# Optimization experiments

Measured on AMD Instinct MI355X. Metric: run time of the kernel, lower is better.

Reference implementation:

```python
"""Hybrid bidirectional encoder layer (macaron SwiGLU + parallel gated token mixers), applied to two request batches with the same weights.

Inputs:
  x_prompt (BATCH, SEQ, D_MODEL), x_sample (DEC_BATCH, DEC_SEQ, D_MODEL), and per-layer weights with a leading DEPTH axis.
Outputs:
  (y_prompt (BATCH, SEQ, D_MODEL), y_sample (DEC_BATCH, DEC_SEQ, D_MODEL))

Layer (sandwich RMSNorm around every sub-layer):
  x += 1/2 * post(SwiGLU_1(pre(x)))
  x += post(W_out[ sig(g_A) * (A(pre(x)) W_A) + sig(g_B) * (B(pre(x)) W_B) ])
  x += 1/2 * post(SwiGLU_2(pre(x)))
  A: LongNet-style dilated sliding-window attention, 3 head groups (window, dilation) in
     {(128,1),(512,4),(2048,16)}, keys gathered by stride on both sides, group outputs mixed by
     their softmax denominators; partial rotary (theta 5e5) on the first quarter of head dims.
  B: 2-D neighbourhood attention on a (ROWS, 64) token grid, min(8,ROWS) x 16 clamped window,
     learned per-head 2-D relative position bias.
"""
import jax, jax.numpy as jnp
from jax import lax

D_MODEL = 1024
BATCH = 2
SEQ = 8192
DEPTH = 1
DEC_BATCH = 2
DEC_SEQ = 16384

HEAD_DIM = 64
DILATED_PAIRS = ((128, 1), (512, 4), (2048, 16))
A_HEADS_PER_GROUP = 4
A_GROUPS = len(DILATED_PAIRS)
A_HEADS = A_HEADS_PER_GROUP * A_GROUPS
A_OUT = A_HEADS_PER_GROUP * HEAD_DIM
B_HEADS = 8
A_WIDTH = A_HEADS * HEAD_DIM
B_WIDTH = B_HEADS * HEAD_DIM
GATE_WIDTH = 2 * D_MODEL
IN_WIDTH = 3 * A_WIDTH + 3 * B_WIDTH + GATE_WIDTH
GRID_W = 64
NA_ROWS = 8
NA_COLS = 16
ROPE_THETA = 500000.0
ROT_DIM = HEAD_DIM // 4
D_FF = 2816
RMS_EPS = 1e-6
NEG = -1e30


def rms_norm(x, g):
    xf = x.astype(jnp.float32)
    y = xf * lax.rsqrt(jnp.mean(xf * xf, axis=-1, keepdims=True) + RMS_EPS)
    return (y * g.astype(jnp.float32)).astype(x.dtype)


def swiglu(h, w_gate, w_up, w_down):
    return (jax.nn.silu(h @ w_gate) * (h @ w_up)) @ w_down


def partial_rotary(x):
    S = x.shape[1]
    half = ROT_DIM // 2
    inv_freq = ROPE_THETA ** (-jnp.arange(0, ROT_DIM, 2, dtype=jnp.float32) / ROT_DIM)
    ang = jnp.arange(S, dtype=jnp.float32)[:, None] * inv_freq[None, :]
    cos = jnp.cos(ang)[None, :, None, :]
    sin = jnp.sin(ang)[None, :, None, :]
    xr = x[..., :ROT_DIM].astype(jnp.float32)
    x1, x2 = xr[..., :half], xr[..., half:]
    rot = jnp.concatenate([x1 * cos - x2 * sin, x2 * cos + x1 * sin], axis=-1).astype(x.dtype)
    return jnp.concatenate([rot, x[..., ROT_DIM:]], axis=-1)


def dilated_window_group(q, k, v, window, dilation):
    """Bidirectional dilated sliding window: query t attends to t + dilation*j, |j| <= R,
    R = window // (2*dilation). Residue classes t = m*dilation + r form subsequences where
    this is a banded window of radius R, swept in blocks of R queries over 3R gathered keys.
    q,k,v: (B, S, H, E). Returns output (B, S, H, E) and log-denominator (B, S, H)."""
    B, S, H, E = q.shape
    R = window // (2 * dilation)
    L = S // dilation
    nb = -(-L // R)
    Lp = nb * R

    def to_sub(x):
        return x.reshape(B, L, dilation, H, E).transpose(0, 2, 1, 3, 4)

    qb = jnp.pad(to_sub(q), ((0, 0), (0, 0), (0, Lp - L), (0, 0), (0, 0)))
    qb = qb.reshape(B, dilation, nb, R, H, E)

    def windows(x):
        xp = jnp.pad(to_sub(x), ((0, 0), (0, 0), (R, Lp - L + R), (0, 0), (0, 0)))
        xb = xp.reshape(B, dilation, nb + 2, R, H, E)
        return jnp.concatenate([xb[:, :, :-2], xb[:, :, 1:-1], xb[:, :, 2:]], axis=3)

    kw = windows(k)
    vw = windows(v)
    s = jnp.einsum('bdnqhe,bdnkhe->bdnhqk', qb, kw).astype(jnp.float32) * (E ** -0.5)
    qpos = (jnp.arange(nb) * R)[:, None] + jnp.arange(R)[None, :]
    kpos = (jnp.arange(nb) * R - R)[:, None] + jnp.arange(3 * R)[None, :]
    valid = (jnp.abs(kpos[:, None, :] - qpos[:, :, None]) <= R) \
        & (kpos >= 0)[:, None, :] & (kpos < L)[:, None, :]
    s = jnp.where(valid[None, None, :, None], s, NEG)
    lse = jax.nn.logsumexp(s, axis=-1)
    p = jnp.exp(s - lse[..., None])
    o = jnp.einsum('bdnhqk,bdnkhe->bdnqhe', p.astype(v.dtype), vw)
    o = o.reshape(B, dilation, Lp, H, E)[:, :, :L]
    o = o.transpose(0, 2, 1, 3, 4).reshape(B, S, H, E)
    lse = lse.transpose(0, 1, 2, 4, 3).reshape(B, dilation, Lp, H)[:, :, :L]
    lse = lse.transpose(0, 2, 1, 3).reshape(B, S, H)
    return o, lse


def neighbourhood_attention(q, k, v, rpb):
    """2-D neighbourhood attention on the (ROWS, GRID_W) grid. q,k,v: (B, S, H, E);
    rpb: (H, 2*NA_ROWS-1, 2*NA_COLS-1). Each grid row of queries gathers its kh key rows."""
    B, S, H, E = q.shape
    rows = S // GRID_W
    kh = min(NA_ROWS, rows)
    qg = q.reshape(B, rows, GRID_W, H, E)
    kg = k.reshape(B, rows, GRID_W, H, E)
    vg = v.reshape(B, rows, GRID_W, H, E)
    ri = jnp.arange(rows)
    rs = jnp.clip(ri - kh // 2, 0, rows - kh)
    row_idx = rs[:, None] + jnp.arange(kh)[None, :]
    k_rows = kg[:, row_idx]
    v_rows = vg[:, row_idx]
    cj = jnp.arange(GRID_W)
    cs = jnp.clip(cj - NA_COLS // 2, 0, GRID_W - NA_COLS)
    col_valid = (cj[None, :] >= cs[:, None]) & (cj[None, :] < cs[:, None] + NA_COLS)
    dr_idx = row_idx - ri[:, None] + (NA_ROWS - 1)
    dc_idx = jnp.clip(cj[None, :] - cj[:, None] + (NA_COLS - 1), 0, 2 * NA_COLS - 2)
    bias = rpb[:, dr_idx[:, None, :, None], dc_idx[None, :, None, :]]
    bias = bias.transpose(1, 0, 2, 3, 4).astype(jnp.float32)
    s = jnp.einsum('brqhe,brakhe->brhqak', qg, k_rows).astype(jnp.float32) * (E ** -0.5)
    s = jnp.where(col_valid[:, None, :], s + bias[None], NEG)
    p = jax.nn.softmax(s.reshape(B, rows, H, GRID_W, kh * GRID_W), axis=-1)
    p = p.reshape(B, rows, H, GRID_W, kh, GRID_W).astype(v.dtype)
    o = jnp.einsum('brhqak,brakhe->brqhe', p, v_rows)
    return o.reshape(B, S, H, E)


def token_mixer(h, w_in, b_gate, rpb, w_branch_a, w_branch_b, w_out):
    B, S, _ = h.shape
    proj = h @ w_in
    o0 = 0
    qa = proj[..., o0:o0 + A_WIDTH].reshape(B, S, A_HEADS, HEAD_DIM); o0 += A_WIDTH
    ka = proj[..., o0:o0 + A_WIDTH].reshape(B, S, A_HEADS, HEAD_DIM); o0 += A_WIDTH
    va = proj[..., o0:o0 + A_WIDTH].reshape(B, S, A_HEADS, HEAD_DIM); o0 += A_WIDTH
    qb = proj[..., o0:o0 + B_WIDTH].reshape(B, S, B_HEADS, HEAD_DIM); o0 += B_WIDTH
    kb = proj[..., o0:o0 + B_WIDTH].reshape(B, S, B_HEADS, HEAD_DIM); o0 += B_WIDTH
    vb = proj[..., o0:o0 + B_WIDTH].reshape(B, S, B_HEADS, HEAD_DIM); o0 += B_WIDTH
    g = proj[..., o0:o0 + GATE_WIDTH] + b_gate

    qa = partial_rotary(qa)
    ka = partial_rotary(ka)
    outs, lses = [], []
    for gi, (window, dilation) in enumerate(DILATED_PAIRS):
        sl = slice(gi * A_HEADS_PER_GROUP, (gi + 1) * A_HEADS_PER_GROUP)
        o, lse = dilated_window_group(qa[:, :, sl], ka[:, :, sl], va[:, :, sl], window, dilation)
        outs.append(o)
        lses.append(lse)
    alpha = jax.nn.softmax(jnp.stack(lses, axis=0), axis=0)
    oa = jnp.sum(alpha[..., None] * jnp.stack(outs, axis=0).astype(jnp.float32), axis=0)
    ya = oa.astype(h.dtype).reshape(B, S, A_OUT) @ w_branch_a

    ob = neighbourhood_attention(qb, kb, vb, rpb)
    yb = ob.reshape(B, S, B_WIDTH) @ w_branch_b

    gates = jax.nn.sigmoid(g.astype(jnp.float32)).astype(h.dtype)
    ga, gb = gates[..., :D_MODEL], gates[..., D_MODEL:]
    return (ga * ya + gb * yb) @ w_out


def encoder_stack(x, ffn1_pre_g, ffn1_post_g, ffn1_w_gate, ffn1_w_up, ffn1_w_down,
                  mix_pre_g, mix_post_g, w_in, b_gate, rpb, w_branch_a, w_branch_b, w_out,
                  ffn2_pre_g, ffn2_post_g, ffn2_w_gate, ffn2_w_up, ffn2_w_down):
    for l in range(DEPTH):
        h = rms_norm(x, ffn1_pre_g[l])
        x = x + 0.5 * rms_norm(swiglu(h, ffn1_w_gate[l], ffn1_w_up[l], ffn1_w_down[l]), ffn1_post_g[l])
        h = rms_norm(x, mix_pre_g[l])
        m = token_mixer(h, w_in[l], b_gate[l], rpb[l], w_branch_a[l], w_branch_b[l], w_out[l])
        x = x + rms_norm(m, mix_post_g[l])
        h = rms_norm(x, ffn2_pre_g[l])
        x = x + 0.5 * rms_norm(swiglu(h, ffn2_w_gate[l], ffn2_w_up[l], ffn2_w_down[l]), ffn2_post_g[l])
    return x


def setup_inputs(seed: int = 0) -> dict:
    key = jax.random.key(seed)
    ks = jax.random.split(key, 20)
    f32 = jnp.float32

    def nrm(k, shape, scale):
        return jax.random.normal(k, shape, f32) * scale

    def gain(k):
        return 1.0 + 0.1 * jax.random.normal(k, (DEPTH, D_MODEL), f32)

    return {
        "x_prompt": jax.random.normal(ks[0], (BATCH, SEQ, D_MODEL), f32),
        "x_sample": jax.random.normal(ks[1], (DEC_BATCH, DEC_SEQ, D_MODEL), f32),
        "ffn1_pre_g": gain(ks[2]),
        "ffn1_post_g": gain(ks[3]),
        "ffn1_w_gate": nrm(ks[4], (DEPTH, D_MODEL, D_FF), D_MODEL ** -0.5),
        "ffn1_w_up": nrm(ks[5], (DEPTH, D_MODEL, D_FF), D_MODEL ** -0.5),
        "ffn1_w_down": nrm(ks[6], (DEPTH, D_FF, D_MODEL), D_FF ** -0.5),
        "mix_pre_g": gain(ks[7]),
        "mix_post_g": gain(ks[8]),
        "w_in": nrm(ks[9], (DEPTH, D_MODEL, IN_WIDTH), D_MODEL ** -0.5),
        "b_gate": nrm(ks[10], (DEPTH, GATE_WIDTH), 0.1),
        "rpb": nrm(ks[11], (DEPTH, B_HEADS, 2 * NA_ROWS - 1, 2 * NA_COLS - 1), 0.5),
        "w_branch_a": nrm(ks[12], (DEPTH, A_OUT, D_MODEL), A_OUT ** -0.5),
        "w_branch_b": nrm(ks[13], (DEPTH, B_WIDTH, D_MODEL), B_WIDTH ** -0.5),
        "w_out": nrm(ks[14], (DEPTH, D_MODEL, D_MODEL), D_MODEL ** -0.5),
        "ffn2_pre_g": gain(ks[15]),
        "ffn2_post_g": gain(ks[16]),
        "ffn2_w_gate": nrm(ks[17], (DEPTH, D_MODEL, D_FF), D_MODEL ** -0.5),
        "ffn2_w_up": nrm(ks[18], (DEPTH, D_MODEL, D_FF), D_MODEL ** -0.5),
        "ffn2_w_down": nrm(ks[19], (DEPTH, D_FF, D_MODEL), D_FF ** -0.5),
    }


def reference(x_prompt, x_sample, ffn1_pre_g, ffn1_post_g, ffn1_w_gate, ffn1_w_up, ffn1_w_down,
              mix_pre_g, mix_post_g, w_in, b_gate, rpb, w_branch_a, w_branch_b, w_out,
              ffn2_pre_g, ffn2_post_g, ffn2_w_gate, ffn2_w_up, ffn2_w_down):
    y_prompt = encoder_stack(x_prompt, ffn1_pre_g, ffn1_post_g, ffn1_w_gate, ffn1_w_up, ffn1_w_down,
                             mix_pre_g, mix_post_g, w_in, b_gate, rpb, w_branch_a, w_branch_b, w_out,
                             ffn2_pre_g, ffn2_post_g, ffn2_w_gate, ffn2_w_up, ffn2_w_down)
    y_sample = encoder_stack(x_sample, ffn1_pre_g, ffn1_post_g, ffn1_w_gate, ffn1_w_up, ffn1_w_down,
                             mix_pre_g, mix_post_g, w_in, b_gate, rpb, w_branch_a, w_branch_b, w_out,
                             ffn2_pre_g, ffn2_post_g, ffn2_w_gate, ffn2_w_up, ffn2_w_down)
    return (y_prompt, y_sample)
```

## Files before the change

kernel.hip:

```cpp
#include <hip/hip_runtime.h>
#include <hip/hip_cooperative_groups.h>
#include <cstdio>
#include <cstdint>
namespace cg = cooperative_groups;

#define LAS __attribute__((address_space(3)))
typedef unsigned short bf16_t;
typedef short bf16x8 __attribute__((ext_vector_type(8)));
typedef short s16x4 __attribute__((ext_vector_type(4)));
typedef float f32x4 __attribute__((ext_vector_type(4)));
typedef float f32x16 __attribute__((ext_vector_type(16)));
typedef unsigned u32x4 __attribute__((ext_vector_type(4)));
typedef unsigned u32x2 __attribute__((ext_vector_type(2)));

constexpr int DM = 1024, FF = 2816, TALL = 49152, TP = 16384, TC = 16384, NCH = 3;
constexpr int INW = 5888, GOFF = 3840;
constexpr int NWAVES = 8, NTHR = 512;
constexpr float RMS_EPS = 1e-6f;
constexpr float LOG2E = 1.4426950408889634f;
constexpr float QSCALE = 0.125f * LOG2E;
constexpr float NEGBIG = -1e30f;

constexpr size_t MiB = 1u << 20;
constexpr size_t WS_WGU1 = 0, WS_WD1 = 11 * MiB, WS_WIN = 16 * MiB + MiB / 2, WS_WA = 28 * MiB, WS_WB = 28 * MiB + MiB / 2, WS_WOUT = 29 * MiB + MiB / 2,
                 WS_WGU2 = 31 * MiB + MiB / 2, WS_WD2 = 42 * MiB + MiB / 2, WS_ROPE = 48 * MiB, WS_LSE = 49 * MiB;
constexpr size_t WS_H = 50 * MiB;
constexpr size_t WS_A1 = 146 * MiB;
constexpr size_t WS_D = 410 * MiB;
constexpr size_t WS_BAR = 506 * MiB;
constexpr size_t WS_END = 507 * MiB;
constexpr size_t WS_PROJ = 146 * MiB;
constexpr size_t WS_OG = 330 * MiB;
constexpr size_t WS_OA = 354 * MiB;
constexpr size_t WS_OB = 362 * MiB;
constexpr size_t WS_Z = 378 * MiB;

#ifndef STOP_AFTER
#define STOP_AFTER 99
#endif
#ifndef SKIP_A
#define SKIP_A 0
#endif
#ifndef SKIP_B
#define SKIP_B 0
#endif
constexpr int LDS_BYTES = 131072 + 16384;

typedef float f32x2_t __attribute__((ext_vector_type(2))); typedef __bf16 bf16x2_t __attribute__((ext_vector_type(2)));
__device__ __forceinline__ unsigned cvt_pk_bf16(float lo, float hi) { f32x2_t v = {lo, hi}; bf16x2_t b = __builtin_convertvector(v, bf16x2_t); return __builtin_bit_cast(unsigned, b); }
__device__ __forceinline__ float bf_lo(unsigned u) { return __uint_as_float(u << 16); }
__device__ __forceinline__ float bf_hi(unsigned u) { return __uint_as_float(u & 0xffff0000u); }
__device__ __forceinline__ float fexp2(float x) { return __builtin_amdgcn_exp2f(x); }
__device__ __forceinline__ float frcp(float x) { return __builtin_amdgcn_rcpf(x); }
__device__ __forceinline__ float sigmoidf_(float x) { return frcp(1.0f + fexp2(-x * LOG2E)); }
__device__ __forceinline__ float wave_sum(float v) {
#pragma unroll
    for (int o = 1; o < 64; o <<= 1) v += __shfl_xor(v, o);
    return v;
}

namespace pg8 {
constexpr int BM = 256, BK = 64, HALF = 128, HTB = HALF * BK * 2, STAGE_BYTES = 8 * HTB, NXCD = 8, WGM = 8;
__host__ __device__ __forceinline__ int lds_byte(int r, int c) { const int st = (r >> 4) * 2 + (c >> 5), rr = r & 15, cc = c & 31, ob = rr * 64 + cc * 2; return st * 1024 + (ob ^ (((ob >> 9) & 1) << 5)); }
__host__ __device__ __forceinline__ void stage_rc(int b, int& R, int& C) { const int st = b / 1024, sb = b % 1024, swz = sb ^ (((sb >> 9) & 1) << 5); R = (st >> 1) * 16 + swz / 64; C = (st & 1) * 32 + (swz % 64) / 2; }
__host__ __device__ __forceinline__ int perm32(int rho) { const int n = rho >> 4, i = rho & 15; return 8 * (i >> 2) + 4 * n + (i & 3); }

struct Unit { int pm, pn; };
struct Gemm { const bf16_t* A; const bf16_t* Bt; int M, N, K; };

struct StaticOrder {
    int nM, nN, nwg, G, c;
    __device__ void init(int M, int N, int G_, int c_) { nM = M / BM; nN = N / BM; nwg = nM * nN; G = G_; c = c_; }
    __device__ bool next(int i, Unit& u) const {
        const long L = (long)i * G + c; if (L >= nwg) return false;
        int wgid = (int)L; { const int q = nwg / NXCD, r = nwg % NXCD, xcd = wgid % NXCD, off = wgid / NXCD; wgid = (xcd < r ? xcd * (q + 1) : r * (q + 1) + (xcd - r) * q) + off; }
        const int nig = WGM * nN, gid = wgid / nig, fm = gid * WGM, gsz = (nM - fm) < WGM ? (nM - fm) : WGM;
        u.pm = fm + ((wgid % nig) % gsz); u.pn = (wgid % nig) / gsz; return true;
    }
};

template <class Epi>
// ... 164 lines not shown
    bf16_t* Z; const bf16_t* P; int goff;
    __device__ __forceinline__ void operator()(const AccT& acc, const Unit& u, int wr, int wc, int fr, int fq) const {
        const int row0 = u.pm * 256 + wr * 64 + fr, col0 = u.pn * 256 + wc * 32 + 8 * fq;
        const unsigned zl = (unsigned)(row0 * DM + col0) * 2u, gl = (unsigned)(row0 * INW + goff + col0) * 2u;
#pragma unroll
        for (int ai = 0; ai < 2; ++ai)
#pragma unroll
            for (int m = 0; m < 4; ++m) {
                unsigned zo_ = zl + (unsigned)((ai * 128 + m * 16) * DM) * 2u, go_ = gl + (unsigned)((ai * 128 + m * 16) * INW) * 2u; OPAQUE(zo_); OPAQUE(go_);
                char* zp = (char*)Z + zo_; const char* gp = (const char*)P + go_;
#pragma unroll
                for (int bj = 0; bj < 2; ++bj) { const f32x4 v0 = acc[ai][bj][m][0], v1 = acc[ai][bj][m][1];
                    const u32x4 gw = *(const u32x4*)(gp + bj * 256);
                    float r[8];
                    r[0] = bf_lo(gw.x) * v0[0]; r[1] = bf_hi(gw.x) * v0[1]; r[2] = bf_lo(gw.y) * v0[2]; r[3] = bf_hi(gw.y) * v0[3];
                    r[4] = bf_lo(gw.z) * v1[0]; r[5] = bf_hi(gw.z) * v1[1]; r[6] = bf_lo(gw.w) * v1[2]; r[7] = bf_hi(gw.w) * v1[3];
                    if (ADD) { const u32x4 zo = *(const u32x4*)(zp + bj * 256);
                        r[0] += bf_lo(zo.x); r[1] += bf_hi(zo.x); r[2] += bf_lo(zo.y); r[3] += bf_hi(zo.y); r[4] += bf_lo(zo.z); r[5] += bf_hi(zo.z); r[6] += bf_lo(zo.w); r[7] += bf_hi(zo.w); }
                    u32x4 w; w.x = cvt_pk_bf16(r[0], r[1]); w.y = cvt_pk_bf16(r[2], r[3]); w.z = cvt_pk_bf16(r[4], r[5]); w.w = cvt_pk_bf16(r[6], r[7]);
                    *(u32x4*)(zp + bj * 256) = w; }
                asm volatile("" ::: "memory"); }
    }
};

struct Args {
    const float* in[20];
    float* out;
    unsigned char* ws;
};

__device__ __forceinline__ void transpose_item(const float* W, int ldw, int sc, bf16_t* WT, int K, int n0, int k0, LAS float* scr, int lane) {
#pragma unroll 8
    for (int i = 0; i < 32; ++i) { const int kk = 2 * i + (lane >> 5); scr[kk * 33 + (lane & 31)] = W[(size_t)(k0 + kk) * ldw + sc]; }
    asm volatile("s_waitcnt lgkmcnt(0)" ::: "memory");
    const int c = lane & 7;
#pragma unroll
    for (int j = 0; j < 4; ++j) { const int n = (lane >> 3) + 8 * j; const LAS float* s = scr + (8 * c) * 33 + n;
        u32x4 o; o.x = cvt_pk_bf16(s[0 * 33], s[1 * 33]); o.y = cvt_pk_bf16(s[2 * 33], s[3 * 33]); o.z = cvt_pk_bf16(s[4 * 33], s[5 * 33]); o.w = cvt_pk_bf16(s[6 * 33], s[7 * 33]);
        *(u32x4*)(WT + (size_t)(n0 + n) * K + k0 + 8 * c) = o; }
    asm volatile("s_waitcnt lgkmcnt(0)" ::: "memory");
}
template <int KIND>
__device__ __forceinline__ void transpose_items(const float* W0, const float* W1, int ldw, bf16_t* WT, int K, int N, LAS float* scr, int lane, int gw, int NGW) {
    const int nblk = N / 32, nitems = (K / 64) * nblk;
    for (int it = gw; it < nitems; it += NGW) {
        const int kb = it / nblk, nb = it % nblk, n0 = nb * 32, n = n0 + (lane & 31);
        const float* W = W0; int sc = n;
        if (KIND == 1) { const int tile = n >> 8, bj = (n >> 7) & 1, j = n & 127; W = bj ? W1 : W0; sc = tile * 128 + j; }
        if (KIND == 2) { if (n < 1536 && (n & 63) < 16) { const int p = n & 15; const int d = (p < 8) ? ((p & 3) + ((p >> 2) << 3)) : (4 + (p & 3) + (((p - 8) >> 2) << 3)); sc = (n & ~15) + d; } }
        transpose_item(W, ldw, sc, WT, K, n0, kb * 64, scr, lane);
    }
}

template <bool HAS_D, bool HAS_H>
__device__ __forceinline__ void row_pass(const float* xa, const float* xb, const bf16_t* D, const float* gpost, float dscale, float* xout, const float* gpre, bf16_t* hout, int lane, int gw, int NGW) {
    f32x4 gp[4], gq[4];
#pragma unroll
    for (int j = 0; j < 4; ++j) { if (HAS_D) gp[j] = *(const f32x4*)(gpost + 4 * lane + 256 * j); if (HAS_H) gq[j] = *(const f32x4*)(gpre + 4 * lane + 256 * j); }
    for (int row = gw; row < TALL; row += NGW) {
        const float* xr = (row < TP) ? xa + (size_t)row * DM : xb + (size_t)(row - TP) * DM;
        f32x4 v[4];
#pragma unroll
        for (int j = 0; j < 4; ++j) v[j] = *(const f32x4*)(xr + 4 * lane + 256 * j);
        if (HAS_D) {
            f32x4 d[4]; float ss = 0.f;
#pragma unroll
            for (int j = 0; j < 4; ++j) { const u32x2 w = *(const u32x2*)(D + (size_t)row * DM + 4 * lane + 256 * j);
                d[j] = (f32x4){bf_lo(w.x), bf_hi(w.x), bf_lo(w.y), bf_hi(w.y)}; ss += (d[j][0] * d[j][0] + d[j][1] * d[j][1]) + (d[j][2] * d[j][2] + d[j][3] * d[j][3]); }
            const float r = dscale * __builtin_amdgcn_rsqf(wave_sum(ss) * (1.0f / DM) + RMS_EPS);
#pragma unroll
            for (int j = 0; j < 4; ++j) { v[j] = v[j] + d[j] * gp[j] * r; *(f32x4*)(xout + (size_t)row * DM + 4 * lane + 256 * j) = v[j]; }
        }
        if (HAS_H) {
            float ss = 0.f;
#pragma unroll
            for (int j = 0; j < 4; ++j) ss += (v[j][0] * v[j][0] + v[j][1] * v[j][1]) + (v[j][2] * v[j][2] + v[j][3] * v[j][3]);
            const float r = __builtin_amdgcn_rsqf(wave_sum(ss) * (1.0f / DM) + RMS_EPS);
#pragma unroll
            for (int j = 0; j < 4; ++j) { const f32x4 o = v[j] * gq[j] * r; u32x2 w; w.x = cvt_pk_bf16(o[0], o[1]); w.y = cvt_pk_bf16(o[2], o[3]);
                *(u32x2*)(hout + (size_t)row * DM + 4 * lane + 256 * j) = w; }
        }
    }
}

constexpr int KS = 144;
constexpr int WAVE_LDS = 2 * 32 * KS;
constexpr int RPB_OFF = 81920;
__device__ __forceinline__ int crow(int r, int hi) { return (r & 3) + 8 * (r >> 2) + 4 * hi; }
__device__ __forceinline__ s16x4 vtr(LAS const unsigned char* p) { return __builtin_bit_cast(s16x4, __builtin_amdgcn_ds_read_tr16_b64_v4i16((LAS s16x4*)p)); }

struct KVRegs { u32x4 k[4], v[4]; };

#define ATT_LOAD(R, tokexpr) do { _Pragma("unroll") for (int _i = 0; _i < 4; ++_i) { const int _rowi = (lane >> 3) + 8 * _i; const size_t _tok = (size_t)(tokexpr); \
        const bf16_t* _p = proj + _tok * INW + 8 * (lane & 7); R.k[_i] = *(const u32x4*)(_p + kcol); R.v[_i] = *(const u32x4*)(_p + vcol); } } while (0)
#define ATT_STORE(R) do { _Pragma("unroll") for (int _i = 0; _i < 4; ++_i) { const int _rowi = (lane >> 3) + 8 * _i; \
        *(LAS u32x4*)(wl + _rowi * KS + 16 * (lane & 7)) = R.k[_i]; *(LAS u32x4*)(wl + 32 * KS + _rowi * KS + 16 * (lane & 7)) = R.v[_i]; } } while (0)
#define ATT_QK(s) do { s = (f32x16){0.f,0.f,0.f,0.f,0.f,0.f,0.f,0.f,0.f,0.f,0.f,0.f,0.f,0.f,0.f,0.f}; _Pragma("unroll") for (int _d = 0; _d < 4; ++_d) { \
        const bf16x8 _kf = *(const LAS bf16x8*)(wl + q32 * KS + 32 * _d + 16 * hi); s = __builtin_amdgcn_mfma_f32_32x32x16_bf16(_kf, qr[_d], s, 0, 0, 0); } } while (0)
#define ATT_SOFTMAX_PV(s) do { \
        float _tm = s[0]; _Pragma("unroll") for (int _r = 1; _r < 16; ++_r) _tm = fmaxf(_tm, s[_r]); \
        _tm = fmaxf(_tm, __shfl_xor(_tm, 32)); \
        const float _mn = fmaxf(m_run, _tm), _al = fexp2(m_run - _mn); m_run = _mn; \
        float _sum = 0.f; _Pragma("unroll") for (int _r = 0; _r < 16; ++_r) { s[_r] = fexp2(s[_r] - _mn); _sum += s[_r]; } \
        l_run = l_run * _al + _sum; \
        _Pragma("unroll") for (int _r = 0; _r < 16; ++_r) { oT0[_r] *= _al; oT1[_r] *= _al; } \
        u32x4 _p0, _p1; _p0.x = cvt_pk_bf16(s[0], s[1]); _p0.y = cvt_pk_bf16(s[2], s[3]); _p0.z = cvt_pk_bf16(s[4], s[5]); _p0.w = cvt_pk_bf16(s[6], s[7]); \
        _p1.x = cvt_pk_bf16(s[8], s[9]); _p1.y = cvt_pk_bf16(s[10], s[11]); _p1.z = cvt_pk_bf16(s[12], s[13]); _p1.w = cvt_pk_bf16(s[14], s[15]); \
        const bf16x8 _pb0 = __builtin_bit_cast(bf16x8, _p0), _pb1 = __builtin_bit_cast(bf16x8, _p1); \
        { const s16x4 a = vtr(vtb), b = vtr(vtb + 8 * KS); const bf16x8 vf = (bf16x8){a[0], a[1], a[2], a[3], b[0], b[1], b[2], b[3]}; oT0 = __builtin_amdgcn_mfma_f32_32x32x16_bf16(vf, _pb0, oT0, 0, 0, 0); } \
        { const s16x4 a = vtr(vtb + 16 * KS), b = vtr(vtb + 24 * KS); const bf16x8 vf = (bf16x8){a[0], a[1], a[2], a[3], b[0], b[1], b[2], b[3]}; oT0 = __builtin_amdgcn_mfma_f32_32x32x16_bf16(vf, _pb1, oT0, 0, 0, 0); } \
        { const s16x4 a = vtr(vtb + 64), b = vtr(vtb + 64 + 8 * KS); const bf16x8 vf = (bf16x8){a[0], a[1], a[2], a[3], b[0], b[1], b[2], b[3]}; oT1 = __builtin_amdgcn_mfma_f32_32x32x16_bf16(vf, _pb0, oT1, 0, 0, 0); } \
        { const s16x4 a = vtr(vtb + 64 + 16 * KS), b = vtr(vtb + 64 + 24 * KS); const bf16x8 vf = (bf16x8){a[0], a[1], a[2], a[3], b[0], b[1], b[2], b[3]}; oT1 = __builtin_amdgcn_mfma_f32_32x32x16_bf16(vf, _pb1, oT1, 0, 0, 0); } \
    } while (0)
#define ATT_WRITE_O(orow) do { \
        _Pragma("unroll") for (int _g = 0; _g < 4; ++_g) { \
            u32x2 w0, w1; w0.x = cvt_pk_bf16(oT0[4 * _g] * inv, oT0[4 * _g + 1] * inv); w0.y = cvt_pk_bf16(oT0[4 * _g + 2] * inv, oT0[4 * _g + 3] * inv); \
            w1.x = cvt_pk_bf16(oT1[4 * _g] * inv, oT1[4 * _g + 1] * inv); w1.y = cvt_pk_bf16(oT1[4 * _g + 2] * inv, oT1[4 * _g + 3] * inv); \
            *(u32x2*)((orow) + 8 * _g + 4 * hi) = w0; *(u32x2*)((orow) + 32 + 8 * _g + 4 * hi) = w1; } } while (0)

__device__ __forceinline__ void attnA_unit(int u, const bf16_t* proj, bf16_t* og, float* lse, int S, LAS unsigned char* wl, int lane) {
    const int q32 = lane & 31, hi = lane >> 5;
    const int g = u / 2048, rem = u % 2048, h = rem / 512, idx = rem % 512;
    const int per_seq = S / 32, seq = idx / per_seq, ii = idx % per_seq;
    const int dsh = 2 * g, dl = 1 << dsh;
    const int r = ii & (dl - 1), c = ii >> dsh, L = S >> dsh;
    const int hd = 4 * g + h, qcol = hd * 64, kcol = 768 + hd * 64, vcol = 1536 + hd * 64;
    const size_t seqbase = (size_t)seq * S;
    const int qm = 32 * c + q32;
    const size_t qtok = seqbase + (size_t)qm * dl + r;
    bf16x8 qr[4];
#pragma unroll
    for (int d = 0; d < 4; ++d) qr[d] = *(const bf16x8*)(proj + qtok * INW + qcol + 16 * d + 8 * hi);
    const int m0 = 32 * c - 64;
    LAS const unsigned char* vtb = wl + 32 * KS + (4 * hi + ((lane & 15) >> 2)) * KS + (16 * ((lane >> 4) & 1) + 4 * (lane & 3)) * 2;
    float m_run = -1e29f, l_run = 0.f;
    f32x16 oT0 = (f32x16){0.f,0.f,0.f,0.f,0.f,0.f,0.f,0.f,0.f,0.f,0.f,0.f,0.f,0.f,0.f,0.f}, oT1 = oT0;
    KVRegs R;
#define TOKA(t) (seqbase + (size_t)min(max(m0 + 32 * (t) + _rowi, 0), L - 1) * dl + r)
    ATT_LOAD(R, TOKA(0));
    for (int t = 0; t < 5; ++t) {
        ATT_STORE(R);
        if (t < 4) { ATT_LOAD(R, TOKA(t + 1)); }
        f32x16 s; ATT_QK(s);
#pragma unroll
        for (int rr = 0; rr < 16; ++rr) { const int km = m0 + 32 * t + crow(rr, hi); const int dk = km - qm;
            const bool ok = (km >= 0) && (km < L) && (dk <= 64) && (dk >= -64); s[rr] = ok ? s[rr] : NEGBIG; }
        ATT_SOFTMAX_PV(s);
    }
#undef TOKA
    const float lt = l_run + __shfl_xor(l_run, 32);
    const float inv = frcp(lt);
    bf16_t* orow = og + qtok * 768 + hd * 64;
    ATT_WRITE_O(orow);
    if (hi == 0) lse[qtok * 12 + hd] = m_run + __builtin_amdgcn_logf(lt);
}

__device__ __forceinline__ void attnB_unit(int u, const bf16_t* proj, bf16_t* ob, int S, LAS unsigned char* wl, LAS const float* rpbL, int lane) {
    const int q32 = lane & 31, hi = lane >> 5;
    const int h = u / 512, idx = u % 512;
    const int per_seq = S / 32, seq = idx / per_seq, ii = idx % per_seq;
    const int rp = ii >> 2, cc = ii & 3, rows = S / 64;
    const int ri0 = 2 * rp, qrow = ri0 + (q32 >> 4), qcolg = 16 * cc + (q32 & 15);
    const int qcol = 2304 + h * 64, kcol = 2816 + h * 64, vcol = 3328 + h * 64;
    const size_t seqbase = (size_t)seq * S;
    const size_t qtok = seqbase + (size_t)qrow * 64 + qcolg;
    bf16x8 qr[4];
#pragma unroll
    for (int d = 0; d < 4; ++d) qr[d] = *(const bf16x8*)(proj + qtok * INW + qcol + 16 * d + 8 * hi);
    const int w0 = (cc == 0) ? 0 : (cc == 1) ? 8 : (cc == 2) ? 24 : 32;
    const int rs0 = min(max(ri0 - 4, 0), rows - 8), rs1 = min(max(ri0 - 3, 0), rows - 8);
    const int ntile = rs1 + 8 - rs0;
    const int rsq = min(max(qrow - 4, 0), rows - 8), csq = min(max(qcolg - 8, 0), 48);
    LAS const unsigned char* vtb = wl + 32 * KS + (4 * hi + ((lane & 15) >> 2)) * KS + (16 * ((lane >> 4) & 1) + 4 * (lane & 3)) * 2;
    LAS const float* rb = rpbL + h * 465;
    float m_run = -1e29f, l_run = 0.f;
    f32x16 oT0 = (f32x16){0.f,0.f,0.f,0.f,0.f,0.f,0.f,0.f,0.f,0.f,0.f,0.f,0.f,0.f,0.f,0.f}, oT1 = oT0;
    KVRegs R;
#define TOKB(t) (seqbase + (size_t)(rs0 + (t)) * 64 + w0 + _rowi)
    ATT_LOAD(R, TOKB(0));
    for (int t = 0; t < ntile; ++t) {
        ATT_STORE(R);
        if (t + 1 < ntile) { ATT_LOAD(R, TOKB(t + 1)); }
        f32x16 s; ATT_QK(s);
        const int kr = rs0 + t;
        const bool rowok = (kr >= rsq) && (kr < rsq + 8);
        const int bi0 = (kr - qrow + 7) * 31 + (w0 - qcolg + 15);
#pragma unroll
        for (int rr = 0; rr < 16; ++rr) { const int kv = crow(rr, hi); const int ck = w0 + kv;
            const bool ok = rowok && (ck >= csq) && (ck < csq + 16);
            const int bi = min(max(bi0 + kv, 0), 464);
            s[rr] = ok ? s[rr] + rb[bi] : NEGBIG; }
        ATT_SOFTMAX_PV(s);
    }
#undef TOKB
    const float lt = l_run + __shfl_xor(l_run, 32);
    const float inv = frcp(lt);
    bf16_t* orow = ob + qtok * 512 + h * 64;
    ATT_WRITE_O(orow);
}


#define XB_TMO      128
#define XB_XCNT(j)  (256  + 64 * (j))
#define XB_XSUB(j)  (1280 + 64 * (j))
#define XB_XGEN(j)  (2304 + 64 * (j))
#define XB_TOP      3328
#define XB_TOPGEN   3392
#define XCD_BAR_WORDS 3456
#define XB_SPIN_CAP (1u << 18)
__device__ __forceinline__ unsigned xb_ld(unsigned* p)              { return __hip_atomic_load(p, __ATOMIC_RELAXED, __HIP_MEMORY_SCOPE_AGENT); }
__device__ __forceinline__ unsigned xb_add(unsigned* p, unsigned v) { return __hip_atomic_fetch_add(p, v, __ATOMIC_RELAXED, __HIP_MEMORY_SCOPE_AGENT); }
__device__ __forceinline__ unsigned xb_xcc_id() { return (unsigned)__builtin_amdgcn_s_getreg((3 << 11) | 20) & 0xFu; }
#define XB_SPIN(cond, bar) do { unsigned _sp = 0; while (cond) { __builtin_amdgcn_s_sleep(1); \
    if ((++_sp & 255u) == 0u) { if (xb_ld(&(bar)[XB_TMO])) break; if (_sp > XB_SPIN_CAP) { atomicAdd(&(bar)[XB_TMO], 1u); break; } } } } while (0)
struct XcdBarrier { unsigned* bar; unsigned x; volatile LAS unsigned* st; };
__device__ __forceinline__ XcdBarrier xcd_barrier_post(unsigned* bar, volatile LAS unsigned* st) {
    XcdBarrier b; b.bar = bar; b.x = xb_xcc_id(); b.st = st;
    if (threadIdx.x == 0) (void)xb_add(&bar[XB_XCNT(b.x)], 1u);
    return b;
}
__device__ __forceinline__ void xcd_barrier_complete(unsigned* bar, unsigned x, unsigned& nloc, unsigned& nx) {
    const unsigned G = gridDim.x * gridDim.y * gridDim.z;
    unsigned sum, cnt, mine, sp = 0u;
    for (;;) {
        sum = 0u; cnt = 0u; mine = 0u;
#pragma unroll
        for (unsigned j = 0; j < 16; ++j) { const unsigned c = xb_ld(&bar[XB_XCNT(j)]); sum += c; cnt += (c > 0u) ? 1u : 0u; mine = (j == x) ? c : mine; }
        if (sum == G) break;
        __builtin_amdgcn_s_sleep(1);
        if ((++sp & 255u) == 0u) { if (xb_ld(&bar[XB_TMO])) break; if (sp > XB_SPIN_CAP) { atomicAdd(&bar[XB_TMO], 1u); break; } }
    }
    nloc = mine > 0u ? mine : 1u; nx = cnt > 0u ? cnt : 1u;
}
__device__ __forceinline__ void xcd_barrier(const XcdBarrier& b) {
    asm volatile("s_waitcnt vmcnt(0)" ::: "memory");
    __syncthreads();
    if (threadIdx.x == 0) {
        unsigned* bar = b.bar;
        __builtin_amdgcn_s_waitcnt(0);
        unsigned nloc = b.st[0], nx = b.st[1];
        if (nloc == 0u) { xcd_barrier_complete(bar, b.x, nloc, nx); b.st[0] = nloc; b.st[1] = nx; }
        const unsigned old = xb_add(&bar[XB_XSUB(b.x)], 1u);
        const unsigned gen = old / nloc;
        if (old + 1u == (gen + 1u) * nloc) {
            __builtin_amdgcn_fence(__ATOMIC_RELEASE, "agent");
            asm volatile("s_waitcnt vmcnt(0)" ::: "memory");
// ... 24 lines not shown
    pg8::StaticOrder SO;

        constexpr int ch = CH; constexpr int S = (CH == 0) ? 8192 : 16384;
        const bf16_t* Hc = H + (size_t)ch * TC * DM;
        { pg8::Gemm g{Hc, Win, TC, INW, DM}; SO.init(TC, INW, G, blockIdx.x); EpiProj E{proj, rope, bgate, S - 1}; pg8::gemm_phase(lds, g, SO, E); }
        GSYNC();
        {
            LAS unsigned char* wl = lds + wid * WAVE_LDS;
            for (int u = gw; u < 3 * 4 * (TC / 32); u += NGW) { if (!SKIP_A) attnA_unit(u, proj, og, lse, S, wl, lane); }
        }
        GSYNC();
        {
            LAS float* rpbL = (LAS float*)(lds + RPB_OFF);
            for (int i = tid; i < 8 * 465; i += NTHR) rpbL[i] = rpb[i] * LOG2E;
            __syncthreads();
            LAS unsigned char* wl = lds + wid * WAVE_LDS;
            for (int u = gw; u < 8 * (TC / 32); u += NGW) { if (!SKIP_B) attnB_unit(u, proj, ob, S, wl, rpbL, lane); }
            for (int i = blockIdx.x * NTHR + tid; i < TC * 32; i += G * NTHR) {
                const int tl = i >> 5, h = (i >> 3) & 3, c8 = i & 7;
                const float l0 = lse[tl * 12 + h], l1 = lse[tl * 12 + 4 + h], l2 = lse[tl * 12 + 8 + h];
                const float mx = fmaxf(l0, fmaxf(l1, l2));
                float e0 = fexp2(l0 - mx), e1 = fexp2(l1 - mx), e2 = fexp2(l2 - mx);
                const float is = frcp(e0 + e1 + e2); e0 *= is; e1 *= is; e2 *= is;
                const bf16_t* p = og + (size_t)tl * 768 + h * 64 + c8 * 8;
                const u32x4 v0 = *(const u32x4*)p, v1 = *(const u32x4*)(p + 256), v2 = *(const u32x4*)(p + 512);
                u32x4 w;
                w.x = cvt_pk_bf16(e0 * bf_lo(v0.x) + e1 * bf_lo(v1.x) + e2 * bf_lo(v2.x), e0 * bf_hi(v0.x) + e1 * bf_hi(v1.x) + e2 * bf_hi(v2.x));
                w.y = cvt_pk_bf16(e0 * bf_lo(v0.y) + e1 * bf_lo(v1.y) + e2 * bf_lo(v2.y), e0 * bf_hi(v0.y) + e1 * bf_hi(v1.y) + e2 * bf_hi(v2.y));
                w.z = cvt_pk_bf16(e0 * bf_lo(v0.z) + e1 * bf_lo(v1.z) + e2 * bf_lo(v2.z), e0 * bf_hi(v0.z) + e1 * bf_hi(v1.z) + e2 * bf_hi(v2.z));
                w.w = cvt_pk_bf16(e0 * bf_lo(v0.w) + e1 * bf_lo(v1.w) + e2 * bf_lo(v2.w), e0 * bf_hi(v0.w) + e1 * bf_hi(v1.w) + e2 * bf_hi(v2.w));
                *(u32x4*)(oa + (size_t)tl * 256 + h * 64 + c8 * 8) = w;
            }
        }
        GSYNC();
        { pg8::Gemm g{oa, Wa, TC, DM, 256}; SO.init(TC, DM, G, blockIdx.x); EpiGate<false> E{Z, proj, GOFF}; pg8::gemm_phase(lds, g, SO, E); }
        { pg8::Gemm g{ob, Wb, TC, DM, 512}; SO.init(TC, DM, G, blockIdx.x); EpiGate<true> E{Z, proj, GOFF + DM}; pg8::gemm_phase(lds, g, SO, E); }
        GSYNC();
        { pg8::Gemm g{Z, Wout, TC, DM, DM}; SO.init(TC, DM, G, blockIdx.x); EpiPlain E{Dbuf + (size_t)ch * TC * DM, DM}; pg8::gemm_phase(lds, g, SO, E); }

}

__global__ void __launch_bounds__(NTHR, 2) enc_fwd(Args a) {
    extern __shared__ __attribute__((aligned(16))) unsigned char lds_raw[];
    LAS unsigned char* lds = (LAS unsigned char*)lds_raw;
    cg::grid_group grid = cg::this_grid();
    const int tid = threadIdx.x, lane = tid & 63, wid = __builtin_amdgcn_readfirstlane(tid >> 6);
    const int G = gridDim.x, gw = blockIdx.x * NWAVES + wid, NGW = G * NWAVES;
    unsigned char* ws = a.ws;
    const float* x_p = a.in[0]; const float* x_s = a.in[1];
    bf16_t* Wgu1 = (bf16_t*)(ws + WS_WGU1); bf16_t* Wd1 = (bf16_t*)(ws + WS_WD1); bf16_t* Win = (bf16_t*)(ws + WS_WIN);
    bf16_t* Wa = (bf16_t*)(ws + WS_WA); bf16_t* Wb = (bf16_t*)(ws + WS_WB); bf16_t* Wout = (bf16_t*)(ws + WS_WOUT);
    bf16_t* Wgu2 = (bf16_t*)(ws + WS_WGU2); bf16_t* Wd2 = (bf16_t*)(ws + WS_WD2);
    float* rope = (float*)(ws + WS_ROPE); float* lse = (float*)(ws + WS_LSE);
    bf16_t* H = (bf16_t*)(ws + WS_H); bf16_t* A1 = (bf16_t*)(ws + WS_A1); bf16_t* Dbuf = (bf16_t*)(ws + WS_D);
    bf16_t* proj = (bf16_t*)(ws + WS_PROJ); bf16_t* og = (bf16_t*)(ws + WS_OG); bf16_t* oa = (bf16_t*)(ws + WS_OA); bf16_t* ob = (bf16_t*)(ws + WS_OB); bf16_t* Z = (bf16_t*)(ws + WS_Z);
    float* out = a.out;
    volatile LAS unsigned* xst = (volatile LAS unsigned*)(lds + 131072 + 8192);
    if (tid < 2) xst[tid] = 0u;
    __syncthreads();
    const XcdBarrier xbar = xcd_barrier_post((unsigned*)(ws + WS_BAR), xst);

    {
        LAS float* scr = (LAS float*)(lds + wid * 16384);
        transpose_items<1>(a.in[4], a.in[5], FF, Wgu1, DM, 2 * FF, scr, lane, gw, NGW);
        transpose_items<0>(a.in[6], nullptr, DM, Wd1, FF, DM, scr, lane, gw, NGW);
        transpose_items<2>(a.in[9], nullptr, INW, Win, DM, INW, scr, lane, gw, NGW);
        transpose_items<0>(a.in[12], nullptr, DM, Wa, 256, DM, scr, lane, gw, NGW);
        transpose_items<0>(a.in[13], nullptr, DM, Wb, 512, DM, scr, lane, gw, NGW);
        transpose_items<0>(a.in[14], nullptr, DM, Wout, DM, DM, scr, lane, gw, NGW);
        transpose_items<1>(a.in[17], a.in[18], FF, Wgu2, DM, 2 * FF, scr, lane, gw, NGW);
        transpose_items<0>(a.in[19], nullptr, DM, Wd2, FF, DM, scr, lane, gw, NGW);
        for (int i = blockIdx.x * NTHR + tid; i < 16384 * 8; i += G * NTHR) {
            const int pos = i >> 3, f = i & 7;
            const double invf = (f == 0) ? 1.0 : (f == 1) ? 0.19392274474868576 : (f == 2) ? 0.03760603093086393 : (f == 3) ? 0.007292664737217109 : (f == 4) ? 0.001414213562373095
                              : (f == 5) ? 0.0002742481756762073 : (f == 6) ? 5.318295896944988e-05 : 1.031338537721246e-05;
            const float angf = (float)pos * (float)invf;
            double tt = (double)angf * 0.15915494309189535; tt -= floor(tt);
            const float fr = (float)tt;
            rope[pos * 16 + f] = __builtin_amdgcn_cosf(fr); rope[pos * 16 + 8 + f] = __builtin_amdgcn_sinf(fr);
        }
        row_pass<false, true>(x_p, x_s, nullptr, nullptr, 0.f, nullptr, a.in[2], H, lane, gw, NGW);
    }
    CGSYNC();
    pg8::StaticOrder SO;
    { pg8::Gemm g{H, Wgu1, TALL, 2 * FF, DM}; SO.init(TALL, 2 * FF, G, blockIdx.x); EpiSwiglu E{A1}; pg8::gemm_phase(lds, g, SO, E); }
    GSYNC();
    { pg8::Gemm g{A1, Wd1, TALL, DM, FF}; SO.init(TALL, DM, G, blockIdx.x); EpiPlain E{Dbuf, DM}; pg8::gemm_phase(lds, g, SO, E); }
    GSYNC();
    row_pass<true, true>(x_p, x_s, Dbuf, a.in[3], 0.5f, out, a.in[7], H, lane, gw, NGW);
    GSYNC();
    if (STOP_AFTER <= 1) return;
    if (STOP_AFTER <= 1) return;
    mixer_chunk<0>(xbar, lds, G, gw, NGW, H, Win, Wa, Wb, Wout, proj, og, lse, oa, ob, Z, Dbuf, rope, a.in[10], a.in[11]);
    mixer_chunk<1>(xbar, lds, G, gw, NGW, H, Win, Wa, Wb, Wout, proj, og, lse, oa, ob, Z, Dbuf, rope, a.in[10], a.in[11]);
    mixer_chunk<2>(xbar, lds, G, gw, NGW, H, Win, Wa, Wb, Wout, proj, og, lse, oa, ob, Z, Dbuf, rope, a.in[10], a.in[11]);
    GSYNC();
    row_pass<true, true>(out, out + (size_t)TP * DM, Dbuf, a.in[8], 1.0f, out, a.in[15], H, lane, gw, NGW);
    GSYNC();
    if (STOP_AFTER <= 2) return;
    if (STOP_AFTER <= 2) return;
    { pg8::Gemm g{H, Wgu2, TALL, 2 * FF, DM}; SO.init(TALL, 2 * FF, G, blockIdx.x); EpiSwiglu E{A1}; pg8::gemm_phase(lds, g, SO, E); }
    GSYNC();
    { pg8::Gemm g{A1, Wd2, TALL, DM, FF}; SO.init(TALL, DM, G, blockIdx.x); EpiPlain E{Dbuf, DM}; pg8::gemm_phase(lds, g, SO, E); }
    GSYNC();
    row_pass<true, false>(out, out + (size_t)TP * DM, Dbuf, a.in[16], 0.5f, out, nullptr, nullptr, lane, gw, NGW);
}

extern "C" void kernel_launch(void* const* d_in, const int* in_sizes, int n_in, void* d_out, int out_size, void* d_ws, size_t ws_size, hipStream_t stream) {
    static int grid = 0;
    if (grid == 0) {
        if (n_in != 20 || out_size != TALL * DM || ws_size < WS_END) { fprintf(stderr, "kernel_launch: unexpected shapes (n_in %d out %d ws %zu)\n", n_in, out_size, ws_size); grid = -1; return; }
        int dev = 0, cus = 0, per_cu = 0;
        hipGetDevice(&dev);
        hipDeviceGetAttribute(&cus, hipDeviceAttributeMultiprocessorCount, dev);
        hipFuncSetAttribute((const void*)enc_fwd, hipFuncAttributeMaxDynamicSharedMemorySize, LDS_BYTES);
        hipOccupancyMaxActiveBlocksPerMultiprocessor(&per_cu, (const void*)enc_fwd, NTHR, LDS_BYTES);
        if (per_cu < 1) per_cu = 1;
        grid = cus * per_cu;
        (void)hipGetLastError();
    }
    if (grid < 0) return;
    if (hipMemsetAsync((char*)d_ws + WS_BAR, 0, 16384, stream) != hipSuccess) { fprintf(stderr, "memset of barrier words failed\n"); return; }
    Args a{};
    for (int i = 0; i < 20; ++i) a.in[i] = (const float*)d_in[i];
    a.out = (float*)d_out; a.ws = (unsigned char*)d_ws;
    void* args[] = {&a};
    hipError_t e = hipLaunchCooperativeKernel((const void*)enc_fwd, dim3(grid), dim3(NTHR), args, LDS_BYTES, stream);
    if (e != hipSuccess) fprintf(stderr, "cooperative launch failed: %s (grid %d)\n", hipGetErrorString(e), grid);
}
```

Baseline: 2.952 ms.

## Double-buffer attention KV loads, skip redundant softmax rescales, keep residual in bf16

Both attention inner loops now prefetch K/V two tiles ahead using two register sets. The dilated-window loop is fully unrolled with boundary masks applied only on edge tiles, and the neighbourhood loop uses a precomputed bitmask plus direct bias pointer offsets. Online softmax skips the accumulator rescale when no lane's running max increases. Separately, the intermediate residual stream is stored as bf16 in a new workspace buffer, and the D buffer now aliases H, cutting memory traffic and footprint at some cost in numerical precision.

```diff
diff --git a/kernel.hip b/kernel.hip
--- a/kernel.hip
+++ b/kernel.hip
@@ -26,7 +26,8 @@
                  WS_WGU2 = 31 * MiB + MiB / 2, WS_WD2 = 42 * MiB + MiB / 2, WS_ROPE = 48 * MiB, WS_LSE = 49 * MiB;
 constexpr size_t WS_H = 50 * MiB;
 constexpr size_t WS_A1 = 146 * MiB;
-constexpr size_t WS_D = 410 * MiB;
+constexpr size_t WS_D = WS_H;
+constexpr size_t WS_XB = 410 * MiB;
 constexpr size_t WS_BAR = 506 * MiB;
 constexpr size_t WS_END = 507 * MiB;
 constexpr size_t WS_PROJ = 146 * MiB;
@@ -297,16 +298,21 @@
     }
 }
 
-template <bool HAS_D, bool HAS_H>
-__device__ __forceinline__ void row_pass(const float* xa, const float* xb, const bf16_t* D, const float* gpost, float dscale, float* xout, const float* gpre, bf16_t* hout, int lane, int gw, int NGW) {
+template <bool HAS_D, bool HAS_H, bool XIN16, bool XOUT16>
+__device__ __forceinline__ void row_pass(const float* xa, const float* xb, const bf16_t* x16in, const bf16_t* D, const float* gpost, float dscale, float* xout, bf16_t* x16out, const float* gpre, bf16_t* hout, int lane, int gw, int NGW) {
     f32x4 gp[4], gq[4];
 #pragma unroll
     for (int j = 0; j < 4; ++j) { if (HAS_D) gp[j] = *(const f32x4*)(gpost + 4 * lane + 256 * j); if (HAS_H) gq[j] = *(const f32x4*)(gpre + 4 * lane + 256 * j); }
     for (int row = gw; row < TALL; row += NGW) {
-        const float* xr = (row < TP) ? xa + (size_t)row * DM : xb + (size_t)(row - TP) * DM;
         f32x4 v[4];
-#pragma unroll
-        for (int j = 0; j < 4; ++j) v[j] = *(const f32x4*)(xr + 4 * lane + 256 * j);
+        if (XIN16) {
+#pragma unroll
+            for (int j = 0; j < 4; ++j) { const u32x2 w = *(const u32x2*)(x16in + (size_t)row * DM + 4 * lane + 256 * j); v[j] = (f32x4){bf_lo(w.x), bf_hi(w.x), bf_lo(w.y), bf_hi(w.y)}; }
+        } else {
+            const float* xr = (row < TP) ? xa + (size_t)row * DM : xb + (size_t)(row - TP) * DM;
+#pragma unroll
+            for (int j = 0; j < 4; ++j) v[j] = *(const f32x4*)(xr + 4 * lane + 256 * j);
+        }
         if (HAS_D) {
             f32x4 d[4]; float ss = 0.f;
 #pragma unroll
@@ -314,7 +320,9 @@
                 d[j] = (f32x4){bf_lo(w.x), bf_hi(w.x), bf_lo(w.y), bf_hi(w.y)}; ss += (d[j][0] * d[j][0] + d[j][1] * d[j][1]) + (d[j][2] * d[j][2] + d[j][3] * d[j][3]); }
             const float r = dscale * __builtin_amdgcn_rsqf(wave_sum(ss) * (1.0f / DM) + RMS_EPS);
 #pragma unroll
-            for (int j = 0; j < 4; ++j) { v[j] = v[j] + d[j] * gp[j] * r; *(f32x4*)(xout + (size_t)row * DM + 4 * lane + 256 * j) = v[j]; }
+            for (int j = 0; j < 4; ++j) { v[j] = v[j] + d[j] * gp[j] * r;
+                if (XOUT16) { u32x2 w; w.x = cvt_pk_bf16(v[j][0], v[j][1]); w.y = cvt_pk_bf16(v[j][2], v[j][3]); *(u32x2*)(x16out + (size_t)row * DM + 4 * lane + 256 * j) = w; }
+                else *(f32x4*)(xout + (size_t)row * DM + 4 * lane + 256 * j) = v[j]; }
         }
         if (HAS_H) {
             float ss = 0.f;
@@ -345,10 +353,10 @@
 #define ATT_SOFTMAX_PV(s) do { \
         float _tm = s[0]; _Pragma("unroll") for (int _r = 1; _r < 16; ++_r) _tm = fmaxf(_tm, s[_r]); \
         _tm = fmaxf(_tm, __shfl_xor(_tm, 32)); \
-        const float _mn = fmaxf(m_run, _tm), _al = fexp2(m_run - _mn); m_run = _mn; \
-        float _sum = 0.f; _Pragma("unroll") for (int _r = 0; _r < 16; ++_r) { s[_r] = fexp2(s[_r] - _mn); _sum += s[_r]; } \
-        l_run = l_run * _al + _sum; \
-        _Pragma("unroll") for (int _r = 0; _r < 16; ++_r) { oT0[_r] *= _al; oT1[_r] *= _al; } \
+        if (__any(_tm > m_run)) { const float _mn = fmaxf(m_run, _tm), _al = fexp2(m_run - _mn); m_run = _mn; l_run *= _al; \
+            _Pragma("unroll") for (int _r = 0; _r < 16; ++_r) { oT0[_r] *= _al; oT1[_r] *= _al; } } \
+        float _sum = 0.f; _Pragma("unroll") for (int _r = 0; _r < 16; ++_r) { s[_r] = fexp2(s[_r] - m_run); _sum += s[_r]; } \
+        l_run += _sum; \
         u32x4 _p0, _p1; _p0.x = cvt_pk_bf16(s[0], s[1]); _p0.y = cvt_pk_bf16(s[2], s[3]); _p0.z = cvt_pk_bf16(s[4], s[5]); _p0.w = cvt_pk_bf16(s[6], s[7]); \
         _p1.x = cvt_pk_bf16(s[8], s[9]); _p1.y = cvt_pk_bf16(s[10], s[11]); _p1.z = cvt_pk_bf16(s[12], s[13]); _p1.w = cvt_pk_bf16(s[14], s[15]); \
         const bf16x8 _pb0 = __builtin_bit_cast(bf16x8, _p0), _pb1 = __builtin_bit_cast(bf16x8, _p1); \
@@ -380,18 +388,27 @@
     LAS const unsigned char* vtb = wl + 32 * KS + (4 * hi + ((lane & 15) >> 2)) * KS + (16 * ((lane >> 4) & 1) + 4 * (lane & 3)) * 2;
     float m_run = -1e29f, l_run = 0.f;
     f32x16 oT0 = (f32x16){0.f,0.f,0.f,0.f,0.f,0.f,0.f,0.f,0.f,0.f,0.f,0.f,0.f,0.f,0.f,0.f}, oT1 = oT0;
-    KVRegs R;
+    KVRegs Ra, Rb;
 #define TOKA(t) (seqbase + (size_t)min(max(m0 + 32 * (t) + _rowi, 0), L - 1) * dl + r)
-    ATT_LOAD(R, TOKA(0));
-    for (int t = 0; t < 5; ++t) {
-        ATT_STORE(R);
-        if (t < 4) { ATT_LOAD(R, TOKA(t + 1)); }
-        f32x16 s; ATT_QK(s);
-#pragma unroll
-        for (int rr = 0; rr < 16; ++rr) { const int km = m0 + 32 * t + crow(rr, hi); const int dk = km - qm;
-            const bool ok = (km >= 0) && (km < L) && (dk <= 64) && (dk >= -64); s[rr] = ok ? s[rr] : NEGBIG; }
-        ATT_SOFTMAX_PV(s);
-    }
+#define A_TILE(t) do { \
+        f32x16 s; ATT_QK(s); \
+        const int kb0 = m0 + 32 * (t); \
+        if (kb0 < 0 || kb0 + 32 > L) { \
+            _Pragma("unroll") for (int rr = 0; rr < 16; ++rr) { const int km = kb0 + crow(rr, hi); const int dk = km - qm; \
+                const bool ok = (km >= 0) && (km < L) && (dk <= 64) && (dk >= -64); s[rr] = ok ? s[rr] : NEGBIG; } \
+        } else if ((t) == 0) { \
+            _Pragma("unroll") for (int rr = 0; rr < 16; ++rr) s[rr] = (crow(rr, hi) >= q32) ? s[rr] : NEGBIG; \
+        } else if ((t) == 4) { \
+            _Pragma("unroll") for (int rr = 0; rr < 16; ++rr) s[rr] = (crow(rr, hi) <= q32) ? s[rr] : NEGBIG; \
+        } \
+        ATT_SOFTMAX_PV(s); } while (0)
+    ATT_LOAD(Ra, TOKA(0)); ATT_LOAD(Rb, TOKA(1));
+    ATT_STORE(Ra); ATT_LOAD(Ra, TOKA(2)); A_TILE(0);
+    ATT_STORE(Rb); ATT_LOAD(Rb, TOKA(3)); A_TILE(1);
+    ATT_STORE(Ra); ATT_LOAD(Ra, TOKA(4)); A_TILE(2);
+    ATT_STORE(Rb); A_TILE(3);
+    ATT_STORE(Ra); A_TILE(4);
+#undef A_TILE
 #undef TOKA
     const float lt = l_run + __shfl_xor(l_run, 32);
     const float inv = frcp(lt);
@@ -418,25 +435,30 @@
     const int rsq = min(max(qrow - 4, 0), rows - 8), csq = min(max(qcolg - 8, 0), 48);
     LAS const unsigned char* vtb = wl + 32 * KS + (4 * hi + ((lane & 15) >> 2)) * KS + (16 * ((lane >> 4) & 1) + 4 * (lane & 3)) * 2;
     LAS const float* rb = rpbL + h * 465;
+    const unsigned vmaskh = (0xFFFFu << (csq - w0)) >> (4 * hi);
     float m_run = -1e29f, l_run = 0.f;
     f32x16 oT0 = (f32x16){0.f,0.f,0.f,0.f,0.f,0.f,0.f,0.f,0.f,0.f,0.f,0.f,0.f,0.f,0.f,0.f}, oT1 = oT0;
-    KVRegs R;
+    KVRegs Ra, Rb;
 #define TOKB(t) (seqbase + (size_t)(rs0 + (t)) * 64 + w0 + _rowi)
-    ATT_LOAD(R, TOKB(0));
-    for (int t = 0; t < ntile; ++t) {
-        ATT_STORE(R);
-        if (t + 1 < ntile) { ATT_LOAD(R, TOKB(t + 1)); }
-        f32x16 s; ATT_QK(s);
-        const int kr = rs0 + t;
-        const bool rowok = (kr >= rsq) && (kr < rsq + 8);
-        const int bi0 = (kr - qrow + 7) * 31 + (w0 - qcolg + 15);
-#pragma unroll
-        for (int rr = 0; rr < 16; ++rr) { const int kv = crow(rr, hi); const int ck = w0 + kv;
-            const bool ok = rowok && (ck >= csq) && (ck < csq + 16);
-            const int bi = min(max(bi0 + kv, 0), 464);
-            s[rr] = ok ? s[rr] + rb[bi] : NEGBIG; }
-        ATT_SOFTMAX_PV(s);
-    }
+#define B_TILE(t) do { \
+        f32x16 s; ATT_QK(s); \
+        const int kr = rs0 + (t); \
+        const bool rowok = (kr >= rsq) && (kr < rsq + 8); \
+        LAS const float* rbt = rb + ((kr - qrow + 7) * 31 + (w0 - qcolg + 15) + 4 * hi); \
+        const unsigned mh = rowok ? vmaskh : 0u; \
+        _Pragma("unroll") for (int rr = 0; rr < 16; ++rr) { const int ko = (rr & 3) + 8 * (rr >> 2); \
+            s[rr] = (mh & (1u << ko)) ? s[rr] + rbt[ko] : NEGBIG; } \
+        ATT_SOFTMAX_PV(s); } while (0)
+    ATT_LOAD(Ra, TOKB(0)); ATT_LOAD(Rb, TOKB(1));
+    for (int t = 0; t < ntile; t += 2) {
+        ATT_STORE(Ra); if (t + 2 < ntile) { ATT_LOAD(Ra, TOKB(t + 2)); }
+        B_TILE(t);
+        if (t + 1 < ntile) {
+            ATT_STORE(Rb); if (t + 3 < ntile) { ATT_LOAD(Rb, TOKB(t + 3)); }
+            B_TILE(t + 1);
+        }
+    }
+#undef B_TILE
 #undef TOKB
     const float lt = l_run + __shfl_xor(l_run, 32);
     const float inv = frcp(lt);
@@ -567,7 +589,7 @@
     bf16_t* Wa = (bf16_t*)(ws + WS_WA); bf16_t* Wb = (bf16_t*)(ws + WS_WB); bf16_t* Wout = (bf16_t*)(ws + WS_WOUT);
     bf16_t* Wgu2 = (bf16_t*)(ws + WS_WGU2); bf16_t* Wd2 = (bf16_t*)(ws + WS_WD2);
     float* rope = (float*)(ws + WS_ROPE); float* lse = (float*)(ws + WS_LSE);
-    bf16_t* H = (bf16_t*)(ws + WS_H); bf16_t* A1 = (bf16_t*)(ws + WS_A1); bf16_t* Dbuf = (bf16_t*)(ws + WS_D);
+    bf16_t* H = (bf16_t*)(ws + WS_H); bf16_t* A1 = (bf16_t*)(ws + WS_A1); bf16_t* Dbuf = (bf16_t*)(ws + WS_D); bf16_t* XB = (bf16_t*)(ws + WS_XB);
     bf16_t* proj = (bf16_t*)(ws + WS_PROJ); bf16_t* og = (bf16_t*)(ws + WS_OG); bf16_t* oa = (bf16_t*)(ws + WS_OA); bf16_t* ob = (bf16_t*)(ws + WS_OB); bf16_t* Z = (bf16_t*)(ws + WS_Z);
     float* out = a.out;
     volatile LAS unsigned* xst = (volatile LAS unsigned*)(lds + 131072 + 8192);
@@ -594,7 +616,7 @@
             const float fr = (float)tt;
             rope[pos * 16 + f] = __builtin_amdgcn_cosf(fr); rope[pos * 16 + 8 + f] = __builtin_amdgcn_sinf(fr);
         }
-        row_pass<false, true>(x_p, x_s, nullptr, nullptr, 0.f, nullptr, a.in[2], H, lane, gw, NGW);
+        row_pass<false, true, false, false>(x_p, x_s, nullptr, nullptr, nullptr, 0.f, nullptr, nullptr, a.in[2], H, lane, gw, NGW);
     }
     CGSYNC();
     pg8::StaticOrder SO;
@@ -602,7 +624,7 @@
     GSYNC();
     { pg8::Gemm g{A1, Wd1, TALL, DM, FF}; SO.init(TALL, DM, G, blockIdx.x); EpiPlain E{Dbuf, DM}; pg8::gemm_phase(lds, g, SO, E); }
     GSYNC();
-    row_pass<true, true>(x_p, x_s, Dbuf, a.in[3], 0.5f, out, a.in[7], H, lane, gw, NGW);
+    row_pass<true, true, false, true>(x_p, x_s, nullptr, Dbuf, a.in[3], 0.5f, nullptr, XB, a.in[7], H, lane, gw, NGW);
     GSYNC();
     if (STOP_AFTER <= 1) return;
     if (STOP_AFTER <= 1) return;
@@ -610,7 +632,7 @@
     mixer_chunk<1>(xbar, lds, G, gw, NGW, H, Win, Wa, Wb, Wout, proj, og, lse, oa, ob, Z, Dbuf, rope, a.in[10], a.in[11]);
     mixer_chunk<2>(xbar, lds, G, gw, NGW, H, Win, Wa, Wb, Wout, proj, og, lse, oa, ob, Z, Dbuf, rope, a.in[10], a.in[11]);
     GSYNC();
-    row_pass<true, true>(out, out + (size_t)TP * DM, Dbuf, a.in[8], 1.0f, out, a.in[15], H, lane, gw, NGW);
+    row_pass<true, true, true, true>(nullptr, nullptr, XB, Dbuf, a.in[8], 1.0f, nullptr, XB, a.in[15], H, lane, gw, NGW);
     GSYNC();
     if (STOP_AFTER <= 2) return;
     if (STOP_AFTER <= 2) return;
@@ -618,7 +640,7 @@
     GSYNC();
     { pg8::Gemm g{A1, Wd2, TALL, DM, FF}; SO.init(TALL, DM, G, blockIdx.x); EpiPlain E{Dbuf, DM}; pg8::gemm_phase(lds, g, SO, E); }
     GSYNC();
-    row_pass<true, false>(out, out + (size_t)TP * DM, Dbuf, a.in[16], 0.5f, out, nullptr, nullptr, lane, gw, NGW);
+    row_pass<true, false, true, false>(nullptr, nullptr, XB, Dbuf, a.in[16], 0.5f, out, nullptr, nullptr, nullptr, lane, gw, NGW);
 }
 
 extern "C" void kernel_launch(void* const* d_in, const int* in_sizes, int n_in, void* d_out, int out_size, void* d_ws, size_t ws_size, hipStream_t stream) {
```

Result: faster. 2.889 ms (-2.1%).
